# Kernel tuning notes

Measured on AMD Instinct MI355X. Metric: run time of the kernel, lower is better.

## Reference

```python
"""Bidirectional hybrid encoder trunk: DEPTH post-norm (DeepNorm) layers, each with
parallel head groups (2-D neighbourhood attention heads + chunked spatial-gating heads)
sharing one combined input projection and one output projection, followed by a
hierarchical (top-1 group, top-2 expert) mixture of SwiGLU experts.

Inputs : x (BATCH, SEQ, D_MODEL) float32 plus per-layer stacked parameters (leading DEPTH axis).
Output : (BATCH, SEQ, D_MODEL).
"""
import jax, jax.numpy as jnp
from jax import lax
import numpy as np

D_MODEL = 1024
BATCH = 4
SEQ = 4096
DEPTH = 4

GRID_W = 64
NA_HEADS = 8
NA_HEAD_DIM = 64
NA_WIN_ROWS = 8
NA_WIN_COLS = 16
D_NA = NA_HEADS * NA_HEAD_DIM
SGU_GROUPS = 8
SGU_GROUP_DIM = 64
SGU_CHUNK = 128
D_SGU = SGU_GROUPS * SGU_GROUP_DIM
D_MIX = D_NA + D_SGU
D_IN = 3 * D_NA + 2 * D_SGU
MOE_GROUPS = 4
MOE_EXPERTS_PER_GROUP = 4
MOE_EXPERTS = MOE_GROUPS * MOE_EXPERTS_PER_GROUP
MOE_TOP_K = 2
D_EXPERT = 256
DEEPNORM_ALPHA = (2 * DEPTH) ** 0.25
DEEPNORM_BETA = (8 * DEPTH) ** -0.25
LN_EPS = 1e-5


def layer_norm(x, g, b):
    xf = x.astype(jnp.float32)
    mu = jnp.mean(xf, axis=-1, keepdims=True)
    xc = xf - mu
    var = jnp.mean(jnp.square(xc), axis=-1, keepdims=True)
    y = xc * lax.rsqrt(var + LN_EPS) * g.astype(jnp.float32) + b.astype(jnp.float32)
    return y.astype(x.dtype)


def rms_norm(x, g):
    xf = x.astype(jnp.float32)
    y = xf * lax.rsqrt(jnp.mean(jnp.square(xf), axis=-1, keepdims=True) + LN_EPS)
    return (y * g.astype(jnp.float32)).astype(x.dtype)


def neighbourhood_attention(q, k, v, rel_bias):
    """q, k, v: (B, T, H, Dh) (q pre-scaled); rel_bias: (H, 2*NA_WIN_ROWS-1, 2*NA_WIN_COLS-1).
    Each token at grid (r, c) attends to a kh x kw window of grid neighbours, the window
    clamped inside the grid. Keys/values are gathered per query grid row (64 queries)."""
    B, T, H, Dh = q.shape
    rows = T // GRID_W
    kh = min(NA_WIN_ROWS, rows)
    kw = NA_WIN_COLS
    qg = q.reshape(B, rows, GRID_W, H, Dh)
    kg = k.reshape(B, rows, GRID_W, H, Dh)
    vg = v.reshape(B, rows, GRID_W, H, Dh)
    cols = np.arange(GRID_W)
    col_start = np.clip(cols - kw // 2, 0, GRID_W - kw)
    col_idx = col_start[:, None] + np.arange(kw)[None, :]
    dc = jnp.asarray(col_idx - cols[:, None], jnp.int32)
    row_start = np.clip(np.arange(rows) - kh // 2, 0, rows - kh)

    def one_row(args):
        r, rs = args
        q_r = lax.dynamic_index_in_dim(qg, r, axis=1, keepdims=False)
        k_r = lax.dynamic_slice_in_dim(kg, rs, kh, axis=1)
        v_r = lax.dynamic_slice_in_dim(vg, rs, kh, axis=1)
        k_n = k_r[:, :, col_idx]
        v_n = v_r[:, :, col_idx]
        dr = rs + jnp.arange(kh, dtype=jnp.int32) - r
        bias = rel_bias[:, dr[None, :, None] + (NA_WIN_ROWS - 1),
                        dc[:, None, :] + (NA_WIN_COLS - 1)]
        s = jnp.einsum('bchd,bicjhd->bhcij', q_r, k_n)
        logits = s.astype(jnp.float32) + bias.astype(jnp.float32)
        p = jax.nn.softmax(logits.reshape(B, H, GRID_W, kh * kw), axis=-1)
        p = p.reshape(B, H, GRID_W, kh, kw).astype(v.dtype)
        return jnp.einsum('bhcij,bicjhd->bchd', p, v_n)

    out = lax.map(one_row, (jnp.arange(rows, dtype=jnp.int32),
                            jnp.asarray(row_start, jnp.int32)))
    return jnp.transpose(out, (1, 0, 2, 3, 4)).reshape(B, T, H * Dh)


def spatial_gating(u, vs, ln_g, ln_b, w_s, b_s):
    """gMLP spatial gating unit over chunks of SGU_CHUNK positions, one 128x128 position
    mixing matrix per channel group (full matrix: bidirectional).
    u, vs: (B, T, D_SGU); w_s: (G, P, P); b_s: (G, P)."""
    B, T, _ = u.shape
    n_chunks = T // SGU_CHUNK
    vg = vs.reshape(B, T, SGU_GROUPS, SGU_GROUP_DIM)
    vg = layer_norm(vg, ln_g.reshape(SGU_GROUPS, SGU_GROUP_DIM), ln_b.reshape(SGU_GROUPS, SGU_GROUP_DIM))
    vg = vg.reshape(B, n_chunks, SGU_CHUNK, SGU_GROUPS, SGU_GROUP_DIM)
    mixed = jnp.einsum('gpq,bnqgd->bnpgd', w_s, vg) + jnp.transpose(b_s)[:, :, None]
    return u * mixed.reshape(B, T, D_SGU)


def hierarchical_moe(h, w_rg, b_rg, w_re, b_re, w_gate, w_up, w_down):
    """Two-level routing: top-1 expert group (weighted by its softmax probability),
    then top-2 experts within that group (softmax over the two selected logits).
    h: (B, T, D). Experts are SwiGLU MLPs of width D_EXPERT."""
    B, T, D = h.shape
    hf = h.reshape(B * T, D)
    g_logits = (hf @ w_rg).astype(jnp.float32) + b_rg.astype(jnp.float32)
    p_group = jax.nn.softmax(g_logits, axis=-1)
    g_star = jnp.argmax(g_logits, axis=-1)
    gate_group = jnp.take_along_axis(p_group, g_star[:, None], axis=1)
    e_logits = ((hf @ w_re).astype(jnp.float32) + b_re.astype(jnp.float32)
                ).reshape(B * T, MOE_GROUPS, MOE_EXPERTS_PER_GROUP)
    e_sel = jnp.take_along_axis(e_logits, g_star[:, None, None], axis=1)[:, 0]
    top_vals, top_idx = lax.top_k(e_sel, MOE_TOP_K)
    top_w = jax.nn.softmax(top_vals, axis=-1)
    within = jnp.sum(jax.nn.one_hot(top_idx, MOE_EXPERTS_PER_GROUP, dtype=jnp.float32)
                     * top_w[..., None], axis=1)
    combine = (jax.nn.one_hot(g_star, MOE_GROUPS, dtype=jnp.float32)[:, :, None]
               * within[:, None, :] * gate_group[:, :, None]).reshape(B * T, MOE_EXPERTS)
    combine = combine.astype(h.dtype)
    y = jnp.zeros_like(hf)
    for e in range(MOE_EXPERTS):
        act = jax.nn.silu(hf @ w_gate[e]) * (hf @ w_up[e])
        y = y + combine[:, e:e + 1] * (act @ w_down[e])
    return y.reshape(B, T, D)


def setup_inputs(seed: int = 0) -> dict:
    key = jax.random.key(seed)
    ks = jax.random.split(key, 20)
    f32 = jnp.float32
    nrm = lambda k, shape, s: jax.random.normal(k, shape, f32) * s
    x = jax.random.normal(ks[0], (BATCH, SEQ, D_MODEL), f32)
    col_scale = jnp.concatenate([jnp.ones((2 * D_NA,), f32),
                                 jnp.full((D_NA,), DEEPNORM_BETA, f32),
                                 jnp.ones((2 * D_SGU,), f32)])
    w_in = nrm(ks[1], (DEPTH, D_MODEL, D_IN), D_MODEL ** -0.5) * col_scale
    w_out = nrm(ks[2], (DEPTH, D_MIX, D_MODEL), DEEPNORM_BETA * D_MIX ** -0.5)
    na_rel_bias = nrm(ks[3], (DEPTH, NA_HEADS, 2 * NA_WIN_ROWS - 1, 2 * NA_WIN_COLS - 1), 0.02)
    sgu_ln_g = 1.0 + nrm(ks[4], (DEPTH, D_SGU), 0.02)
    sgu_ln_b = nrm(ks[5], (DEPTH, D_SGU), 0.02)
    sgu_w = nrm(ks[6], (DEPTH, SGU_GROUPS, SGU_CHUNK, SGU_CHUNK), SGU_CHUNK ** -0.5)
    sgu_b = 1.0 + nrm(ks[7], (DEPTH, SGU_GROUPS, SGU_CHUNK), 0.02)
    mix_norm_g = 1.0 + nrm(ks[8], (DEPTH, D_MIX), 0.02)
    ln1_g = 1.0 + nrm(ks[9], (DEPTH, D_MODEL), 0.02)
    ln1_b = nrm(ks[10], (DEPTH, D_MODEL), 0.02)
    router_group_w = nrm(ks[11], (DEPTH, D_MODEL, MOE_GROUPS), D_MODEL ** -0.5)
    router_group_b = nrm(ks[12], (DEPTH, MOE_GROUPS), 0.01)
    router_expert_w = nrm(ks[13], (DEPTH, D_MODEL, MOE_EXPERTS), D_MODEL ** -0.5)
    router_expert_b = nrm(ks[14], (DEPTH, MOE_EXPERTS), 0.01)
    expert_w_gate = nrm(ks[15], (DEPTH, MOE_EXPERTS, D_MODEL, D_EXPERT), DEEPNORM_BETA * D_MODEL ** -0.5)
    expert_w_up = nrm(ks[16], (DEPTH, MOE_EXPERTS, D_MODEL, D_EXPERT), DEEPNORM_BETA * D_MODEL ** -0.5)
    expert_w_down = nrm(ks[17], (DEPTH, MOE_EXPERTS, D_EXPERT, D_MODEL), DEEPNORM_BETA * D_EXPERT ** -0.5)
    ln2_g = 1.0 + nrm(ks[18], (DEPTH, D_MODEL), 0.02)
    ln2_b = nrm(ks[19], (DEPTH, D_MODEL), 0.02)
    return {"x": x, "w_in": w_in, "w_out": w_out, "na_rel_bias": na_rel_bias,
            "sgu_ln_g": sgu_ln_g, "sgu_ln_b": sgu_ln_b, "sgu_w": sgu_w, "sgu_b": sgu_b,
            "mix_norm_g": mix_norm_g, "ln1_g": ln1_g, "ln1_b": ln1_b,
            "router_group_w": router_group_w, "router_group_b": router_group_b,
            "router_expert_w": router_expert_w, "router_expert_b": router_expert_b,
            "expert_w_gate": expert_w_gate, "expert_w_up": expert_w_up,
            "expert_w_down": expert_w_down, "ln2_g": ln2_g, "ln2_b": ln2_b}


def reference(x, w_in, w_out, na_rel_bias, sgu_ln_g, sgu_ln_b, sgu_w, sgu_b, mix_norm_g,
              ln1_g, ln1_b, router_group_w, router_group_b, router_expert_w, router_expert_b,
              expert_w_gate, expert_w_up, expert_w_down, ln2_g, ln2_b):
    B, T, _ = x.shape
    splits = [D_NA, 2 * D_NA, 3 * D_NA, 3 * D_NA + D_SGU]
    for l in range(DEPTH):
        proj = jnp.einsum('btd,de->bte', x, w_in[l])
        q, k, v, u, vs = jnp.split(proj, splits, axis=-1)
        q = q.reshape(B, T, NA_HEADS, NA_HEAD_DIM) * (NA_HEAD_DIM ** -0.5)
        k = k.reshape(B, T, NA_HEADS, NA_HEAD_DIM)
        v = v.reshape(B, T, NA_HEADS, NA_HEAD_DIM)
        a_out = neighbourhood_attention(q, k, v, na_rel_bias[l])
        s_out = spatial_gating(jax.nn.gelu(u), jax.nn.gelu(vs), sgu_ln_g[l], sgu_ln_b[l],
                               sgu_w[l], sgu_b[l])
        mixed = jnp.concatenate([rms_norm(a_out, mix_norm_g[l, :D_NA]),
                                 rms_norm(s_out, mix_norm_g[l, D_NA:])], axis=-1)
        mix_out = jnp.einsum('bte,ed->btd', mixed, w_out[l])
        x = layer_norm(DEEPNORM_ALPHA * x + mix_out, ln1_g[l], ln1_b[l])
        moe_out = hierarchical_moe(x, router_group_w[l], router_group_b[l],
                                   router_expert_w[l], router_expert_b[l],
                                   expert_w_gate[l], expert_w_up[l], expert_w_down[l])
        x = layer_norm(DEEPNORM_ALPHA * x + moe_out, ln2_g[l], ln2_b[l])
    return x
```

## Files before the change

kernel.hip:

```cpp
#include <hip/hip_runtime.h>
#include <hip/hip_cooperative_groups.h>
#include <stdint.h>
#include <cstdio>
namespace cg = cooperative_groups;

#ifndef MEGA
#define MEGA 1
#endif
#define DUP_PH 0

typedef unsigned short bf16_t;
typedef short bf16x8 __attribute__((ext_vector_type(8)));
typedef float f32x4 __attribute__((ext_vector_type(4)));
typedef unsigned u32x4 __attribute__((ext_vector_type(4)));
typedef unsigned u32x2 __attribute__((ext_vector_type(2)));

#define NTOK 16384
#define LN_EPS 1e-5f
#define ALPHA 1.681792830507429f
#define NCONV_ITEMS 3985
#define SMEM_BYTES 69632

struct Params {
  const float *x, *w_in, *w_out, *rel_bias, *sgu_ln_g, *sgu_ln_b, *sgu_w, *sgu_b, *mix_g, *ln1_g, *ln1_b,
// ... 176 lines not shown
    const float* src = p.sgu_w + (size_t)l * 131072 + (size_t)j * 8192 + threadIdx.x * 32;
    bf16_t* dst = p.Wsgu + (size_t)j * 8192 + threadIdx.x * 32;
#pragma unroll
    for (int q = 0; q < 4; ++q) {
      const float4 a = *(const float4*)(src + q * 8), b = *(const float4*)(src + q * 8 + 4);
      u32x4 v; v.x = cvt_pk_bf16(a.x, a.y); v.y = cvt_pk_bf16(a.z, a.w); v.z = cvt_pk_bf16(b.x, b.y); v.w = cvt_pk_bf16(b.z, b.w);
      *(u32x4*)(dst + q * 8) = v;
    }
  }
}

__device__ void p1_tile(const Params& p, int l, int t, unsigned char* smem) {
  const int x_ = t & 7, j_ = t >> 3, rd_ = j_ >> 6, lb_ = j_ & 63;
  const int mt = (rd_ < 4) ? (x_ * 16 + (rd_ & 1) * 8 + (lb_ & 7)) : (x_ * 16 + (lb_ & 15));
  const int nt = (rd_ < 4) ? ((rd_ >> 1) * 8 + (lb_ >> 3)) : (16 + (lb_ >> 4));
  const int type = nt >> 2;
  const bool swapped = (type == 2) || (type == 4);
  const int tid = otid(), lane = tid & 63, wid = tid >> 6, wr = wid >> 1, wc = wid & 1;
  const int srow = tid >> 3, sch = tid & 7, qi = lane & 15, g = lane >> 4;
  const bf16_t* A = p.xb + (size_t)(mt * 128 + srow) * 1024 + sch * 8;
  const bf16_t* B = p.Wt_in + (size_t)(nt * 128 + srow) * 1024 + sch * 8;
  f32x4 acc[4][4];
  ZERO_ACC(acc);
  gemm_main(smem, A, A + 32 * 1024, A + 64 * 1024, A + 96 * 1024, B, B + 32 * 1024, B + 64 * 1024, B + 96 * 1024, 16, -1, swapped, acc, NoMid());
  if (!swapped) {
#pragma unroll
    for (int i = 0; i < 4; ++i) {
      const int m = mt * 128 + wr * 64 + i * 16 + qi;
#pragma unroll
      for (int j = 0; j < 4; ++j) {
        const int n = nt * 128 + wc * 64 + j * 16 + 4 * g;
        f32x4 v = acc[i][j];
        if (type == 0) v *= 0.125f;
        if (type == 3) { v[0] = gelu_tanh(v[0]); v[1] = gelu_tanh(v[1]); v[2] = gelu_tanh(v[2]); v[3] = gelu_tanh(v[3]); }
        bf16_t* dst = (type == 3) ? (p.ub + (size_t)m * 512 + (n - 1536)) : (p.qk + (size_t)m * 1024 + n);
        store_bf16x4(dst, v[0], v[1], v[2], v[3]);
      }
    }
  } else {
    const int bidx = (mt * 128) >> 12, tokbase = (mt * 128) & 4095;
    bf16_t* dstb = (type == 2) ? p.vT : p.vnT;
    const int fbase = (type == 2) ? 1024 : 2048;
    if (type == 4) {
#pragma unroll
      for (int i = 0; i < 4; ++i)
#pragma unroll
        for (int j = 0; j < 4; ++j)
#pragma unroll
          for (int r = 0; r < 4; ++r) acc[i][j][r] = gelu_tanh(acc[i][j][r]);
      float gam[4], bet[4];
#pragma unroll
      for (int i = 0; i < 4; ++i) {
        const int f = nt * 128 + wr * 64 + i * 16 + qi - 2048;
        gam[i] = p.sgu_ln_g[l * 512 + f]; bet[i] = p.sgu_ln_b[l * 512 + f];
      }
#pragma unroll
      for (int j = 0; j < 4; ++j)
#pragma unroll
        for (int r = 0; r < 4; ++r) {
          float s1 = acc[0][j][r] + acc[1][j][r] + acc[2][j][r] + acc[3][j][r];
          s1 = row16_sum(s1);
          const float mu = s1 * (1.0f / 64.0f);
          float s2 = 0.f;
#pragma unroll
          for (int i = 0; i < 4; ++i) { const float d = acc[i][j][r] - mu; s2 += d * d; }
          s2 = row16_sum(s2);
          const float rstd = rsqrtf(s2 * (1.0f / 64.0f) + LN_EPS);
#pragma unroll
          for (int i = 0; i < 4; ++i) acc[i][j][r] = (acc[i][j][r] - mu) * rstd * gam[i] + bet[i];
        }
    }
#pragma unroll
    for (int i = 0; i < 4; ++i) {
      const int f = nt * 128 + wr * 64 + i * 16 + qi - fbase;
#pragma unroll
      for (int j = 0; j < 4; ++j) {
        const int tok = tokbase + wc * 64 + j * 16 + 4 * g;
        store_bf16x4(dstb + ((size_t)(bidx * 512 + f)) * 4096 + tok, acc[i][j][0], acc[i][j][1], acc[i][j][2], acc[i][j][3]);
      }
    }
  }
}

__device__ void attn_item(const Params& p, int l, int it, unsigned char* smem) {
  const int h = it & 7, br = it >> 3, r = br & 63, b = br >> 6;
  const int rs = min(max(r - 4, 0), 56);
  const int tid = otid(), lane = tid & 63, w = tid >> 6, qi = lane & 15, g = lane >> 4;
  unsigned char* Kb = smem;
  unsigned char* Vb = smem + 32768;
  float* sbias = (float*)(smem + 32768 + 33792);
  const int c0 = (w == 0) ? 0 : (w == 1) ? 8 : (w == 2) ? 24 : 32;
  const int cq = 16 * w + qi, cs = min(max(cq - 8, 0), 48);
  const size_t tokq = (size_t)b * 4096 + r * 64 + cq;
  const int krow = tid >> 3, kch = tid & 7;
  const int ksoff = krow * 128 + ((kch ^ ((krow >> 1) & 7)) << 4);
  const bf16_t* kg = p.qk + ((size_t)b * 4096 + rs * 64 + krow) * 1024 + 512 + h * 64 + kch * 8;
  const int vd = tid >> 5, vc = tid & 31;
  const int vsoff = vd * 528 + vc * 16;
  const bf16_t* vg = p.vT + ((size_t)(b * 512 + h * 64 + vd)) * 4096 + rs * 64 + vc * 8;
  u32x4 st[8];
  __syncthreads();
  for (int i = tid; i < 465; i += 256) sbias[i] = p.rel_bias[(size_t)(l * 8 + h) * 465 + i];
#pragma unroll
  for (int i = 0; i < 8; ++i) st[i] = *(const u32x4*)(kg + (size_t)(32 * i) * 1024);
#pragma unroll
  for (int i = 0; i < 8; ++i) *(u32x4*)(Kb + ksoff + i * 4096) = st[i];
  bf16x8 qf0 = *(const bf16x8*)(p.qk + tokq * 1024 + h * 64 + g * 8);
  bf16x8 qf1 = *(const bf16x8*)(p.qk + tokq * 1024 + h * 64 + 32 + g * 8);
  __syncthreads();
#pragma unroll
  for (int i = 0; i < 8; ++i) st[i] = *(const u32x4*)(kg + (size_t)(256 + 32 * i) * 1024);
  f32x4 s[8][2];
#pragma unroll
  for (int jh = 0; jh < 2; ++jh) {
#pragma unroll
    for (int jj = 0; jj < 4; ++jj)
#pragma unroll
      for (int ch = 0; ch < 2; ++ch) {
        const int kl = jj * 64 + c0 + 16 * ch + qi;
        const int sw = (kl >> 1) & 7;
        const bf16x8 kf0 = *(const bf16x8*)(Kb + kl * 128 + (((0 + g) ^ sw) << 4));
        const bf16x8 kf1 = *(const bf16x8*)(Kb + kl * 128 + (((4 + g) ^ sw) << 4));
        f32x4 a = {0.f, 0.f, 0.f, 0.f};
        a = __builtin_amdgcn_mfma_f32_16x16x32_bf16(kf0, qf0, a, 0, 0, 0);
        a = __builtin_amdgcn_mfma_f32_16x16x32_bf16(kf1, qf1, a, 0, 0, 0);
        s[jh * 4 + jj][ch] = a;
      }
    if (jh == 0) {
      __syncthreads();
#pragma unroll
      for (int i = 0; i < 8; ++i) *(u32x4*)(Kb + ksoff + i * 4096) = st[i];
#pragma unroll
      for (int i = 0; i < 8; ++i) st[i] = *(const u32x4*)(vg + (size_t)(8 * i) * 4096);
      __syncthreads();
    }
  }
#pragma unroll
  for (int i = 0; i < 8; ++i) *(u32x4*)(Vb + vsoff + i * 8 * 528) = st[i];
#pragma unroll
  for (int i = 0; i < 8; ++i) st[i] = *(const u32x4*)(vg + (size_t)(8 * i) * 4096 + 256);
  float mx = -1e30f;
#pragma unroll
  for (int j = 0; j < 8; ++j)
#pragma unroll
    for (int ch = 0; ch < 2; ++ch)
#pragma unroll
      for (int rg = 0; rg < 4; ++rg) {
        const int kc = c0 + 16 * ch + 4 * g + rg;
        const bool valid = (kc >= cs) && (kc < cs + 16);
        const int bidx = valid ? ((rs + j - r + 7) * 31 + (kc - cq) + 15) : 0;
        const float v = valid ? (s[j][ch][rg] + sbias[bidx]) : -1e30f;
        s[j][ch][rg] = v;
        mx = fmaxf(mx, v);
      }
  mx = fmaxf(mx, __shfl_xor(mx, 16)); mx = fmaxf(mx, __shfl_xor(mx, 32));
  float sum = 0.f;
#pragma unroll
  for (int j = 0; j < 8; ++j)
#pragma unroll
    for (int ch = 0; ch < 2; ++ch)
#pragma unroll
      for (int rg = 0; rg < 4; ++rg) { const float e = __expf(s[j][ch][rg] - mx); s[j][ch][rg] = e; sum += e; }
  sum += __shfl_xor(sum, 16); sum += __shfl_xor(sum, 32);
  const float inv = 1.0f / sum;
  bf16x8 pf[8];
#pragma unroll
  for (int j = 0; j < 8; ++j) {
    u32x4 pw;
    pw.x = cvt_pk_bf16(s[j][0][0], s[j][0][1]); pw.y = cvt_pk_bf16(s[j][0][2], s[j][0][3]);
    pw.z = cvt_pk_bf16(s[j][1][0], s[j][1][1]); pw.w = cvt_pk_bf16(s[j][1][2], s[j][1][3]);
    pf[j] = __builtin_bit_cast(bf16x8, pw);
  }
  f32x4 o[4];
#pragma unroll
  for (int dt = 0; dt < 4; ++dt) o[dt] = (f32x4){0.f, 0.f, 0.f, 0.f};
  __syncthreads();
#pragma unroll
  for (int jh = 0; jh < 2; ++jh) {
#pragma unroll
    for (int jj = 0; jj < 4; ++jj)
#pragma unroll
      for (int dt = 0; dt < 4; ++dt) {
        const unsigned char* vp = Vb + (dt * 16 + qi) * 528 + (jj * 64 + c0 + 4 * g) * 2;
        const u32x2 lo = *(const u32x2*)vp, hi = *(const u32x2*)(vp + 32);
        u32x4 vw; vw.x = lo.x; vw.y = lo.y; vw.z = hi.x; vw.w = hi.y;
        o[dt] = __builtin_amdgcn_mfma_f32_16x16x32_bf16(__builtin_bit_cast(bf16x8, vw), pf[jh * 4 + jj], o[dt], 0, 0, 0);
      }
    if (jh == 0) {
      __syncthreads();
#pragma unroll
      for (int i = 0; i < 8; ++i) *(u32x4*)(Vb + vsoff + i * 8 * 528) = st[i];
      __syncthreads();
    }
  }
  float sq = 0.f;
#pragma unroll
  for (int dt = 0; dt < 4; ++dt) {
    o[dt] *= inv;
    sq += o[dt][0] * o[dt][0] + o[dt][1] * o[dt][1] + o[dt][2] * o[dt][2] + o[dt][3] * o[dt][3];
    store_bf16x4(p.mixed + tokq * 1024 + h * 64 + dt * 16 + 4 * g, o[dt][0], o[dt][1], o[dt][2], o[dt][3]);
  }
  sq += __shfl_xor(sq, 16); sq += __shfl_xor(sq, 32);
  if (g == 0) p.ssq[tokq * 16 + h] = sq;
}

__device__ void sgu_item(const Params& p, int l, int it, unsigned char* smem) {
  const int grp = it & 7, bc = it >> 3, chunk = bc & 31, b = bc >> 5;
  const int tid = otid(), lane = tid & 63, w = tid >> 6, qi = lane & 15, g = lane >> 4;
  const int p0 = 32 * w;
  const int wbase = __builtin_amdgcn_readfirstlane(w) * 1024;
  const int lc = ((tid & 15) ^ ((tid >> 4) & 15)) << 3;
  const bf16_t* wsrc = p.Wsgu + ((size_t)(grp * 128 + (tid >> 4))) * 128 + lc;
  const bf16_t* vsrc = p.vnT + ((size_t)(b * 512 + grp * 64 + (tid >> 4))) * 4096 + chunk * 128 + lc;
  __syncthreads();
#pragma unroll
  for (int i = 0; i < 8; ++i) GLDS16(wsrc + (size_t)(16 * i) * 128, smem + i * 4096 + wbase);
#pragma unroll
  for (int i = 0; i < 4; ++i) GLDS16(vsrc + (size_t)(16 * i) * 4096, smem + 32768 + i * 4096 + wbase);
  asm volatile("s_waitcnt vmcnt(0)" ::: "memory");
  __syncthreads();
  f32x4 acc[2][4];
#pragma unroll
  for (int mt = 0; mt < 2; ++mt)
#pragma unroll
    for (int nt = 0; nt < 4; ++nt) acc[mt][nt] = (f32x4){0.f, 0.f, 0.f, 0.f};
#pragma unroll
  for (int ks = 0; ks < 4; ++ks) {
    const int co = ((ks * 4 + g) ^ qi) << 4;
    bf16x8 wf[2], vf[4];
#pragma unroll
    for (int mt = 0; mt < 2; ++mt) wf[mt] = *(const bf16x8*)(smem + (p0 + 16 * mt + qi) * 256 + co);
#pragma unroll
    for (int nt = 0; nt < 4; ++nt) vf[nt] = *(const bf16x8*)(smem + 32768 + (16 * nt + qi) * 256 + co);
#pragma unroll
    for (int mt = 0; mt < 2; ++mt)
#pragma unroll
      for (int nt = 0; nt < 4; ++nt) acc[mt][nt] = __builtin_amdgcn_mfma_f32_16x16x32_bf16(vf[nt], wf[mt], acc[mt][nt], 0, 0, 0);
  }
#pragma unroll
  for (int mt = 0; mt < 2; ++mt) {
    const int pp = p0 + 16 * mt + qi;
    const size_t tok = (size_t)b * 4096 + chunk * 128 + pp;
    const float bias = p.sgu_b[(size_t)(l * 8 + grp) * 128 + pp];
    float sq = 0.f;
#pragma unroll
    for (int nt = 0; nt < 4; ++nt) {
      const int d = 16 * nt + 4 * g;
      const u32x2 uu = *(const u32x2*)(p.ub + tok * 512 + grp * 64 + d);
      const float u0 = __uint_as_float(uu.x << 16), u1 = __uint_as_float(uu.x & 0xffff0000u);
      const float u2 = __uint_as_float(uu.y << 16), u3 = __uint_as_float(uu.y & 0xffff0000u);
      const float v0 = u0 * (acc[mt][nt][0] + bias), v1 = u1 * (acc[mt][nt][1] + bias);
      const float v2 = u2 * (acc[mt][nt][2] + bias), v3 = u3 * (acc[mt][nt][3] + bias);
      sq += v0 * v0 + v1 * v1 + v2 * v2 + v3 * v3;
      store_bf16x4(p.mixed + tok * 1024 + 512 + grp * 64 + d, v0, v1, v2, v3);
    }
    sq += __shfl_xor(sq, 16); sq += __shfl_xor(sq, 32);
    if (g == 0) p.ssq[tok * 16 + 8 + grp] = sq;
  }
}

__device__ void p3_tile(const Params& p, int l, int t, unsigned char* smem) {
  const int x_ = t & 7, j_ = t >> 3, rd_ = j_ >> 6, lb_ = j_ & 63;
  const int mt = x_ * 16 + rd_ * 8 + (lb_ & 7), nt = lb_ >> 3;
  const int tid = otid(), lane = tid & 63, wid = tid >> 6, wr = wid >> 1, wc = wid & 1;
  const int srow = tid >> 3, sch = tid & 7, qi = lane & 15, g = lane >> 4;
  const bf16_t* A = p.mixed + (size_t)(mt * 128 + srow) * 1024 + sch * 8;
  const bf16_t* B = p.Wt_out + (size_t)(nt * 128 + srow) * 1024 + sch * 8;
  MidScale mid; float rss[4];
#pragma unroll
  for (int i = 0; i < 4; ++i) {
    const int m = mt * 128 + wr * 64 + i * 16 + qi;
    const float4 a0 = *(const float4*)(p.ssq + (size_t)m * 16), a1 = *(const float4*)(p.ssq + (size_t)m * 16 + 4);
    const float4 b0 = *(const float4*)(p.ssq + (size_t)m * 16 + 8), b1 = *(const float4*)(p.ssq + (size_t)m * 16 + 12);
    const float sa = (a0.x + a0.y + a0.z + a0.w) + (a1.x + a1.y + a1.z + a1.w);
    const float sb = (b0.x + b0.y + b0.z + b0.w) + (b1.x + b1.y + b1.z + b1.w);
    const float ra = rsqrtf(sa * (1.0f / 512.0f) + LN_EPS), rb = rsqrtf(sb * (1.0f / 512.0f) + LN_EPS);
    mid.s[i] = ra / rb; rss[i] = rb;
  }
  f32x4 acc[4][4];
  ZERO_ACC(acc);
  gemm_main(smem, A, A + 32 * 1024, A + 64 * 1024, A + 96 * 1024, B, B + 32 * 1024, B + 64 * 1024, B + 96 * 1024, 16, 8, false, acc, mid);
#pragma unroll
  for (int i = 0; i < 4; ++i) {
    const int m = mt * 128 + wr * 64 + i * 16 + qi;
#pragma unroll
    for (int j = 0; j < 4; ++j) {
// ... 285 lines not shown
    const float rstd = rsqrtf(wave_sum(s2) * (1.0f / 1024.0f) + LN_EPS);
#pragma unroll
    for (int q = 0; q < 4; ++q) {
      const int c = q * 256 + lane * 4;
      float4 o;
      o.x = (hv[q * 4 + 0] - mu) * rstd * gg[q].x + bb[q].x; o.y = (hv[q * 4 + 1] - mu) * rstd * gg[q].y + bb[q].y;
      o.z = (hv[q * 4 + 2] - mu) * rstd * gg[q].z + bb[q].z; o.w = (hv[q * 4 + 3] - mu) * rstd * gg[q].w + bb[q].w;
      if (l == 3) *(float4*)(p.out + (size_t)tok * 1024 + c) = o;
      else store_bf16x4(p.xb + (size_t)tok * 1024 + c, o.x, o.y, o.z, o.w);
    }
  }
}

#define XB_TMO      128
#define XB_XCNT(j)  (256  + 64 * (j))
#define XB_XSUB(j)  (1280 + 64 * (j))
#define XB_XGEN(j)  (2304 + 64 * (j))
#define XB_TOP      3328
#define XB_TOPGEN   3392
#define XCD_BAR_WORDS 3456
#define XB_SPIN_CAP (1u << 22)
__device__ __forceinline__ unsigned xb_ld(unsigned* p) { return __hip_atomic_load(p, __ATOMIC_RELAXED, __HIP_MEMORY_SCOPE_AGENT); }
__device__ __forceinline__ unsigned xb_add(unsigned* p, unsigned v) { return __hip_atomic_fetch_add(p, v, __ATOMIC_RELAXED, __HIP_MEMORY_SCOPE_AGENT); }
__device__ __forceinline__ unsigned xb_xcc_id() { return (unsigned)__builtin_amdgcn_s_getreg((3 << 11) | 20) & 0xFu; }
#define XB_SPIN(cond, bar) do { unsigned _sp = 0; while (cond) { __builtin_amdgcn_s_sleep(1); \
    if ((++_sp & 255u) == 0u) { if (xb_ld(&(bar)[XB_TMO])) break; if (_sp > XB_SPIN_CAP) { atomicAdd(&(bar)[XB_TMO], 1u); break; } } } } while (0)
struct XcdBarrier { unsigned* bar; unsigned x; volatile unsigned* st; };
__device__ __forceinline__ XcdBarrier xcd_barrier_post(unsigned* bar, volatile unsigned* st) {
  XcdBarrier b; b.bar = bar; b.x = xb_xcc_id(); b.st = st;
  if (threadIdx.x == 0) (void)xb_add(&bar[XB_XCNT(b.x)], 1u);
  return b;
}
__device__ __forceinline__ void xcd_barrier_complete(unsigned* bar, unsigned x, unsigned& nloc, unsigned& nx) {
  const unsigned G = gridDim.x;
  unsigned sum, cnt, mine, sp = 0u;
  for (;;) {
    sum = 0u; cnt = 0u; mine = 0u;
#pragma unroll
    for (unsigned j = 0; j < 16; ++j) { const unsigned c = xb_ld(&bar[XB_XCNT(j)]); sum += c; cnt += (c > 0u) ? 1u : 0u; mine = (j == x) ? c : mine; }
    if (sum == G) break;
    __builtin_amdgcn_s_sleep(1);
    if ((++sp & 255u) == 0u) { if (xb_ld(&bar[XB_TMO])) break; if (sp > XB_SPIN_CAP) { atomicAdd(&bar[XB_TMO], 1u); break; } }
  }
  nloc = mine > 0u ? mine : 1u; nx = cnt > 0u ? cnt : 1u;
}
__device__ __forceinline__ void xcd_barrier(const XcdBarrier& b) {
  asm volatile("s_waitcnt vmcnt(0)" ::: "memory");
  __syncthreads();
  if (threadIdx.x == 0) {
    unsigned* bar = b.bar;
    __builtin_amdgcn_s_waitcnt(0);
    unsigned nloc = b.st[0], nx = b.st[1];
    if (nloc == 0u) { xcd_barrier_complete(bar, b.x, nloc, nx); b.st[0] = nloc; b.st[1] = nx; }
    const unsigned old = xb_add(&bar[XB_XSUB(b.x)], 1u);
    const unsigned gen = old / nloc;
    if (old + 1u == (gen + 1u) * nloc) {
      __builtin_amdgcn_fence(__ATOMIC_RELEASE, "agent");
      asm volatile("s_waitcnt vmcnt(0)" ::: "memory");
      const unsigned og = xb_add(&bar[XB_TOP], 1u);
      const unsigned tg = og / nx;
      if (og + 1u == (tg + 1u) * nx) xb_add(&bar[XB_TOPGEN], 1u);
      else XB_SPIN(xb_ld(&bar[XB_TOPGEN]) == tg, bar);
      __builtin_amdgcn_fence(__ATOMIC_ACQUIRE, "agent");
      xb_add(&bar[XB_XGEN(b.x)], 1u);
      asm volatile("s_waitcnt vmcnt(0)" ::: "memory");
    } else {
      XB_SPIN(xb_ld(&bar[XB_XGEN(b.x)]) == gen, bar);
      __builtin_amdgcn_fence(__ATOMIC_ACQUIRE, "agent");
      asm volatile("s_waitcnt vmcnt(0)" ::: "memory");
    }
  }
  __syncthreads();
}

__device__ __forceinline__ void run_phase(const Params& p, int ph, int l, int bid, int nblk, unsigned char* smem, float* sbias) {
  switch (ph) {
    case 0: {
      if (bid == 0 && threadIdx.x < 64) p.counts[threadIdx.x] = 0;
      conv_x(p, bid, nblk);
      for (int it = bid; it < NCONV_ITEMS; it += nblk) conv_item(p, 0, it, smem);
    } break;
    case 1: for (int t = bid; t < 2560; t += nblk) p1_tile(p, l, t, smem); break;
    case 2:
      for (int it = bid; it < 3072; it += nblk) {
        if (it < 2048) attn_item(p, l, it, smem); else sgu_item(p, l, it - 2048, smem);
      }
      break;
    case 3: for (int t = bid; t < 1024; t += nblk) p3_tile(p, l, t, smem); break;
    case 4: for (int it = bid; it < NTOK / 32; it += nblk) p4_batch(p, l, it, smem); break;
    case 5: { const int mtot = moe_total_mtiles(p.counts + l * 16), nt = ((mtot + 7) >> 3) * 32; for (int t = bid; t < nt; t += nblk) p5_tile(p, l, t, mtot, smem); } break;
    case 6: { const int mtot = moe_total_mtiles(p.counts + l * 16), nt = ((mtot + 7) >> 3) * 64; for (int t = bid; t < nt; t += nblk) p6_tile(p, l, t, mtot, smem); } break;
    case 7: {
      { const int nw = nblk * 4; int tok = bid * 4 + (threadIdx.x >> 6);
        for (; tok + 3 * nw < NTOK; tok += 4 * nw) p7_tokens<4>(p, l, tok, nw);
        for (; tok < NTOK; tok += nw) p7_tokens<1>(p, l, tok, nw); }
      if (l < 3) for (int it = bid; it < NCONV_ITEMS; it += nblk) conv_item(p, l + 1, it, smem);
    } break;
  }
}

template <int PH>
__global__ void __launch_bounds__(256, 2) phase_kernel(Params p, int l) {
  __shared__ __attribute__((aligned(16))) unsigned char smem[SMEM_BYTES];
  run_phase(p, PH, l, blockIdx.x, gridDim.x, smem, (float*)smem);
}

#if MEGA
__global__ void __launch_bounds__(256, 2) mega_kernel(Params p) {
  __shared__ __attribute__((aligned(16))) unsigned char smem[SMEM_BYTES];
  __shared__ uint4 xb_words;
  float* sbias = (float*)smem;
  cg::grid_group grid = cg::this_grid();
  const int bid = blockIdx.x, nblk = gridDim.x;
  if (threadIdx.x == 0) xb_words = make_uint4(0u, 0u, 0u, 0u);
  __syncthreads();
  XcdBarrier xb = xcd_barrier_post(p.bar, (volatile unsigned*)&xb_words);
  run_phase(p, 0, 0, bid, nblk, smem, sbias);
  if (p.never) grid.sync();
  xcd_barrier(xb);
#pragma unroll 1
  for (int l = 0; l < 4; ++l) {
#pragma unroll 1
    for (int ph = 1; ph <= 7; ++ph) {
      run_phase(p, ph, l, bid, nblk, smem, sbias);
#if DUP_PH
      if (ph == DUP_PH) { xcd_barrier(xb); run_phase(p, ph, l, bid, nblk, smem, sbias); }
#endif
      if (!(l == 3 && ph == 7)) xcd_barrier(xb);
    }
  }
}
#endif

extern "C" void kernel_launch(void* const* d_in, const int* in_sizes, int n_in, void* d_out, int out_size, void* d_ws,
                              size_t ws_size, hipStream_t stream) {
  Params p{};
  p.x = (const float*)d_in[0]; p.w_in = (const float*)d_in[1]; p.w_out = (const float*)d_in[2]; p.rel_bias = (const float*)d_in[3];
  p.sgu_ln_g = (const float*)d_in[4]; p.sgu_ln_b = (const float*)d_in[5]; p.sgu_w = (const float*)d_in[6]; p.sgu_b = (const float*)d_in[7];
  p.mix_g = (const float*)d_in[8]; p.ln1_g = (const float*)d_in[9]; p.ln1_b = (const float*)d_in[10];
  p.rg_w = (const float*)d_in[11]; p.rg_b = (const float*)d_in[12]; p.re_w = (const float*)d_in[13]; p.re_b = (const float*)d_in[14];
  p.w_gate = (const float*)d_in[15]; p.w_up = (const float*)d_in[16]; p.w_down = (const float*)d_in[17];
  p.ln2_g = (const float*)d_in[18]; p.ln2_b = (const float*)d_in[19];
  p.out = (float*)d_out;
  unsigned char* w = (unsigned char*)d_ws;
  size_t o = 0;
  auto take = [&](size_t bytes) { unsigned char* r = w + o; o += (bytes + 255) & ~(size_t)255; return r; };
  p.Wt_in = (bf16_t*)take((size_t)2560 * 1024 * 2);
  p.Wt_out = (bf16_t*)take((size_t)1024 * 1024 * 2);
  p.Wgu = (bf16_t*)take((size_t)16 * 512 * 1024 * 2);
  p.Wdn = (bf16_t*)take((size_t)16 * 1024 * 256 * 2);
  p.Wsgu = (bf16_t*)take((size_t)8 * 128 * 128 * 2);
  p.xb = (bf16_t*)take((size_t)NTOK * 1024 * 2);
  p.x1 = (float*)take((size_t)NTOK * 1024 * 4);
  unsigned char* r1 = take((size_t)NTOK * 2560 * 2);
  p.qk = (bf16_t*)r1;
  p.vT = (bf16_t*)(r1 + (size_t)NTOK * 1024 * 2);
  p.ub = (bf16_t*)(r1 + (size_t)NTOK * 1536 * 2);
  p.vnT = (bf16_t*)(r1 + (size_t)NTOK * 2048 * 2);
  p.y = (bf16_t*)r1;
  p.hb = (bf16_t*)r1;
  unsigned char* r2 = take((size_t)NTOK * 1024 * 2);
  p.mixed = (bf16_t*)r2;
  p.act = (bf16_t*)r2;
  p.ssq = (float*)take((size_t)NTOK * 16 * 4);
  p.wlist = (float*)take((size_t)16 * NTOK * 4);
  p.list = (int*)take((size_t)16 * NTOK * 4);
  p.tokinfo = (int*)take((size_t)NTOK * 4 * 4);
  p.counts = (int*)take(256);
  p.Wr_eh = (bf16_t*)take(16384 * 2); p.Wr_el = (bf16_t*)take(16384 * 2);
// ... 31 lines not shown
```

Before: 2.083 ms.

## Software-pipeline neighbourhood attention items, prefetching next item's K during PV

Turns the per-item attention function into a persistent loop per block. Each iteration issues global loads of all K data for the next item while the current item's PV matmul runs, so load latency is hidden across items. The relative-bias loads also go into registers before the barrier. The phase-2 item split changes: each block first runs every attention item assigned to it, then its SGU items, instead of interleaving over one index range of 3072. This adds 32 more vector registers for the second staging buffer, which may cut occupancy, and the new split may change load balance across blocks.

Measured after the change: 2.061 ms. No clear change (-1.1%).

```diff
diff --git a/kernel.hip b/kernel.hip
--- a/kernel.hip
+++ b/kernel.hip
@@ -282,126 +282,139 @@
   }
 }
 
-__device__ void attn_item(const Params& p, int l, int it, unsigned char* smem) {
-  const int h = it & 7, br = it >> 3, r = br & 63, b = br >> 6;
-  const int rs = min(max(r - 4, 0), 56);
+__device__ void attn_phase(const Params& p, int l, int bid, int nblk, unsigned char* smem) {
   const int tid = otid(), lane = tid & 63, w = tid >> 6, qi = lane & 15, g = lane >> 4;
   unsigned char* Kb = smem;
   unsigned char* Vb = smem + 32768;
   float* sbias = (float*)(smem + 32768 + 33792);
   const int c0 = (w == 0) ? 0 : (w == 1) ? 8 : (w == 2) ? 24 : 32;
   const int cq = 16 * w + qi, cs = min(max(cq - 8, 0), 48);
-  const size_t tokq = (size_t)b * 4096 + r * 64 + cq;
   const int krow = tid >> 3, kch = tid & 7;
   const int ksoff = krow * 128 + ((kch ^ ((krow >> 1) & 7)) << 4);
-  const bf16_t* kg = p.qk + ((size_t)b * 4096 + rs * 64 + krow) * 1024 + 512 + h * 64 + kch * 8;
   const int vd = tid >> 5, vc = tid & 31;
   const int vsoff = vd * 528 + vc * 16;
-  const bf16_t* vg = p.vT + ((size_t)(b * 512 + h * 64 + vd)) * 4096 + rs * 64 + vc * 8;
-  u32x4 st[8];
-  __syncthreads();
-  for (int i = tid; i < 465; i += 256) sbias[i] = p.rel_bias[(size_t)(l * 8 + h) * 465 + i];
-#pragma unroll
-  for (int i = 0; i < 8; ++i) st[i] = *(const u32x4*)(kg + (size_t)(32 * i) * 1024);
-#pragma unroll
-  for (int i = 0; i < 8; ++i) *(u32x4*)(Kb + ksoff + i * 4096) = st[i];
-  bf16x8 qf0 = *(const bf16x8*)(p.qk + tokq * 1024 + h * 64 + g * 8);
-  bf16x8 qf1 = *(const bf16x8*)(p.qk + tokq * 1024 + h * 64 + 32 + g * 8);
-  __syncthreads();
-#pragma unroll
-  for (int i = 0; i < 8; ++i) st[i] = *(const u32x4*)(kg + (size_t)(256 + 32 * i) * 1024);
-  f32x4 s[8][2];
-#pragma unroll
-  for (int jh = 0; jh < 2; ++jh) {
-#pragma unroll
-    for (int jj = 0; jj < 4; ++jj)
-#pragma unroll
-      for (int ch = 0; ch < 2; ++ch) {
-        const int kl = jj * 64 + c0 + 16 * ch + qi;
-        const int sw = (kl >> 1) & 7;
-        const bf16x8 kf0 = *(const bf16x8*)(Kb + kl * 128 + (((0 + g) ^ sw) << 4));
-        const bf16x8 kf1 = *(const bf16x8*)(Kb + kl * 128 + (((4 + g) ^ sw) << 4));
-        f32x4 a = {0.f, 0.f, 0.f, 0.f};
-        a = __builtin_amdgcn_mfma_f32_16x16x32_bf16(kf0, qf0, a, 0, 0, 0);
-        a = __builtin_amdgcn_mfma_f32_16x16x32_bf16(kf1, qf1, a, 0, 0, 0);
-        s[jh * 4 + jj][ch] = a;
+  u32x4 st[8], st2[8];
+#define ATT_ISSUE_K(it_)                                                                                              \
+  do {                                                                                                                \
+    const int h_ = (it_) & 7, br_ = (it_) >> 3, r_ = br_ & 63, b_ = br_ >> 6, rs_ = min(max(r_ - 4, 0), 56);          \
+    const bf16_t* kg_ = p.qk + ((size_t)b_ * 4096 + rs_ * 64 + krow) * 1024 + 512 + h_ * 64 + kch * 8;                \
+    _Pragma("unroll") for (int i = 0; i < 8; ++i) st[i] = *(const u32x4*)(kg_ + (size_t)(32 * i) * 1024);            \
+    _Pragma("unroll") for (int i = 0; i < 8; ++i) st2[i] = *(const u32x4*)(kg_ + (size_t)(256 + 32 * i) * 1024);     \
+  } while (0)
+  int it = bid;
+  if (it < 2048) ATT_ISSUE_K(it);
+  while (it < 2048) {
+    const int h = it & 7, br = it >> 3, r = br & 63, b = br >> 6;
+    const int rs = min(max(r - 4, 0), 56);
+    const size_t tokq = (size_t)b * 4096 + r * 64 + cq;
+    const bf16_t* vg = p.vT + ((size_t)(b * 512 + h * 64 + vd)) * 4096 + rs * 64 + vc * 8;
+    const float rb0 = p.rel_bias[(size_t)(l * 8 + h) * 465 + tid];
+    const float rb1 = p.rel_bias[(size_t)(l * 8 + h) * 465 + min(tid + 256, 464)];
+    bf16x8 qf0 = *(const bf16x8*)(p.qk + tokq * 1024 + h * 64 + g * 8);
+    bf16x8 qf1 = *(const bf16x8*)(p.qk + tokq * 1024 + h * 64 + 32 + g * 8);
+    __syncthreads();
+    sbias[tid] = rb0;
+    if (tid + 256 < 465) sbias[tid + 256] = rb1;
+#pragma unroll
+    for (int i = 0; i < 8; ++i) *(u32x4*)(Kb + ksoff + i * 4096) = st[i];
+#pragma unroll
+    for (int i = 0; i < 8; ++i) st[i] = *(const u32x4*)(vg + (size_t)(8 * i) * 4096);
+    __syncthreads();
+    f32x4 s[8][2];
+#pragma unroll
+    for (int jh = 0; jh < 2; ++jh) {
+#pragma unroll
+      for (int jj = 0; jj < 4; ++jj)
+#pragma unroll
+        for (int ch = 0; ch < 2; ++ch) {
+          const int kl = jj * 64 + c0 + 16 * ch + qi;
+          const int sw = (kl >> 1) & 7;
+          const bf16x8 kf0 = *(const bf16x8*)(Kb + kl * 128 + (((0 + g) ^ sw) << 4));
+          const bf16x8 kf1 = *(const bf16x8*)(Kb + kl * 128 + (((4 + g) ^ sw) << 4));
+          f32x4 a = {0.f, 0.f, 0.f, 0.f};
+          a = __builtin_amdgcn_mfma_f32_16x16x32_bf16(kf0, qf0, a, 0, 0, 0);
+          a = __builtin_amdgcn_mfma_f32_16x16x32_bf16(kf1, qf1, a, 0, 0, 0);
+          s[jh * 4 + jj][ch] = a;
+        }
+      if (jh == 0) {
+        __syncthreads();
+#pragma unroll
+        for (int i = 0; i < 8; ++i) *(u32x4*)(Kb + ksoff + i * 4096) = st2[i];
+#pragma unroll
+        for (int i = 0; i < 8; ++i) st2[i] = *(const u32x4*)(vg + (size_t)(8 * i) * 4096 + 256);
+        __syncthreads();
       }
-    if (jh == 0) {
-      __syncthreads();
-#pragma unroll
-      for (int i = 0; i < 8; ++i) *(u32x4*)(Kb + ksoff + i * 4096) = st[i];
-#pragma unroll
-      for (int i = 0; i < 8; ++i) st[i] = *(const u32x4*)(vg + (size_t)(8 * i) * 4096);
-      __syncthreads();
-    }
-  }
-#pragma unroll
-  for (int i = 0; i < 8; ++i) *(u32x4*)(Vb + vsoff + i * 8 * 528) = st[i];
-#pragma unroll
-  for (int i = 0; i < 8; ++i) st[i] = *(const u32x4*)(vg + (size_t)(8 * i) * 4096 + 256);
-  float mx = -1e30f;
-#pragma unroll
-  for (int j = 0; j < 8; ++j)
-#pragma unroll
-    for (int ch = 0; ch < 2; ++ch)
-#pragma unroll
-      for (int rg = 0; rg < 4; ++rg) {
-        const int kc = c0 + 16 * ch + 4 * g + rg;
-        const bool valid = (kc >= cs) && (kc < cs + 16);
-        const int bidx = valid ? ((rs + j - r + 7) * 31 + (kc - cq) + 15) : 0;
-        const float v = valid ? (s[j][ch][rg] + sbias[bidx]) : -1e30f;
-        s[j][ch][rg] = v;
-        mx = fmaxf(mx, v);
+    }
+#pragma unroll
+    for (int i = 0; i < 8; ++i) *(u32x4*)(Vb + vsoff + i * 8 * 528) = st[i];
+    float mx = -1e30f;
+#pragma unroll
+    for (int j = 0; j < 8; ++j)
+#pragma unroll
+      for (int ch = 0; ch < 2; ++ch)
+#pragma unroll
+        for (int rg = 0; rg < 4; ++rg) {
+          const int kc = c0 + 16 * ch + 4 * g + rg;
+          const bool valid = (kc >= cs) && (kc < cs + 16);
+          const int bidx = valid ? ((rs + j - r + 7) * 31 + (kc - cq) + 15) : 0;
+          const float v = valid ? (s[j][ch][rg] + sbias[bidx]) : -1e30f;
+          s[j][ch][rg] = v;
+          mx = fmaxf(mx, v);
+        }
+    mx = fmaxf(mx, __shfl_xor(mx, 16)); mx = fmaxf(mx, __shfl_xor(mx, 32));
+    float sum = 0.f;
+#pragma unroll
+    for (int j = 0; j < 8; ++j)
+#pragma unroll
+      for (int ch = 0; ch < 2; ++ch)
+#pragma unroll
+        for (int rg = 0; rg < 4; ++rg) { const float e = __expf(s[j][ch][rg] - mx); s[j][ch][rg] = e; sum += e; }
+    sum += __shfl_xor(sum, 16); sum += __shfl_xor(sum, 32);
+    const float inv = 1.0f / sum;
+    bf16x8 pf[8];
+#pragma unroll
+    for (int j = 0; j < 8; ++j) {
+      u32x4 pw;
+      pw.x = cvt_pk_bf16(s[j][0][0], s[j][0][1]); pw.y = cvt_pk_bf16(s[j][0][2], s[j][0][3]);
+      pw.z = cvt_pk_bf16(s[j][1][0], s[j][1][1]); pw.w = cvt_pk_bf16(s[j][1][2], s[j][1][3]);
+      pf[j] = __builtin_bit_cast(bf16x8, pw);
+    }
+    f32x4 o[4];
+#pragma unroll
+    for (int dt = 0; dt < 4; ++dt) o[dt] = (f32x4){0.f, 0.f, 0.f, 0.f};
+    const int itn = it + nblk;
+    __syncthreads();
+#pragma unroll
+    for (int jh = 0; jh < 2; ++jh) {
+#pragma unroll
+      for (int jj = 0; jj < 4; ++jj)
+#pragma unroll
+        for (int dt = 0; dt < 4; ++dt) {
+          const unsigned char* vp = Vb + (dt * 16 + qi) * 528 + (jj * 64 + c0 + 4 * g) * 2;
+          const u32x2 lo = *(const u32x2*)vp, hi = *(const u32x2*)(vp + 32);
+          u32x4 vw; vw.x = lo.x; vw.y = lo.y; vw.z = hi.x; vw.w = hi.y;
+          o[dt] = __builtin_amdgcn_mfma_f32_16x16x32_bf16(__builtin_bit_cast(bf16x8, vw), pf[jh * 4 + jj], o[dt], 0, 0, 0);
+        }
+      if (jh == 0) {
+        __syncthreads();
+#pragma unroll
+        for (int i = 0; i < 8; ++i) *(u32x4*)(Vb + vsoff + i * 8 * 528) = st2[i];
+        if (itn < 2048) ATT_ISSUE_K(itn);
+        __syncthreads();
       }
-  mx = fmaxf(mx, __shfl_xor(mx, 16)); mx = fmaxf(mx, __shfl_xor(mx, 32));
-  float sum = 0.f;
-#pragma unroll
-  for (int j = 0; j < 8; ++j)
-#pragma unroll
-    for (int ch = 0; ch < 2; ++ch)
-#pragma unroll
-      for (int rg = 0; rg < 4; ++rg) { const float e = __expf(s[j][ch][rg] - mx); s[j][ch][rg] = e; sum += e; }
-  sum += __shfl_xor(sum, 16); sum += __shfl_xor(sum, 32);
-  const float inv = 1.0f / sum;
-  bf16x8 pf[8];
-#pragma unroll
-  for (int j = 0; j < 8; ++j) {
-    u32x4 pw;
-    pw.x = cvt_pk_bf16(s[j][0][0], s[j][0][1]); pw.y = cvt_pk_bf16(s[j][0][2], s[j][0][3]);
-    pw.z = cvt_pk_bf16(s[j][1][0], s[j][1][1]); pw.w = cvt_pk_bf16(s[j][1][2], s[j][1][3]);
-    pf[j] = __builtin_bit_cast(bf16x8, pw);
-  }
-  f32x4 o[4];
-#pragma unroll
-  for (int dt = 0; dt < 4; ++dt) o[dt] = (f32x4){0.f, 0.f, 0.f, 0.f};
-  __syncthreads();
-#pragma unroll
-  for (int jh = 0; jh < 2; ++jh) {
-#pragma unroll
-    for (int jj = 0; jj < 4; ++jj)
-#pragma unroll
-      for (int dt = 0; dt < 4; ++dt) {
-        const unsigned char* vp = Vb + (dt * 16 + qi) * 528 + (jj * 64 + c0 + 4 * g) * 2;
-        const u32x2 lo = *(const u32x2*)vp, hi = *(const u32x2*)(vp + 32);
-        u32x4 vw; vw.x = lo.x; vw.y = lo.y; vw.z = hi.x; vw.w = hi.y;
-        o[dt] = __builtin_amdgcn_mfma_f32_16x16x32_bf16(__builtin_bit_cast(bf16x8, vw), pf[jh * 4 + jj], o[dt], 0, 0, 0);
-      }
-    if (jh == 0) {
-      __syncthreads();
-#pragma unroll
-      for (int i = 0; i < 8; ++i) *(u32x4*)(Vb + vsoff + i * 8 * 528) = st[i];
-      __syncthreads();
-    }
-  }
-  float sq = 0.f;
-#pragma unroll
-  for (int dt = 0; dt < 4; ++dt) {
-    o[dt] *= inv;
-    sq += o[dt][0] * o[dt][0] + o[dt][1] * o[dt][1] + o[dt][2] * o[dt][2] + o[dt][3] * o[dt][3];
-    store_bf16x4(p.mixed + tokq * 1024 + h * 64 + dt * 16 + 4 * g, o[dt][0], o[dt][1], o[dt][2], o[dt][3]);
-  }
-  sq += __shfl_xor(sq, 16); sq += __shfl_xor(sq, 32);
-  if (g == 0) p.ssq[tokq * 16 + h] = sq;
+    }
+    float sq = 0.f;
+#pragma unroll
+    for (int dt = 0; dt < 4; ++dt) {
+      o[dt] *= inv;
+      sq += o[dt][0] * o[dt][0] + o[dt][1] * o[dt][1] + o[dt][2] * o[dt][2] + o[dt][3] * o[dt][3];
+      store_bf16x4(p.mixed + tokq * 1024 + h * 64 + dt * 16 + 4 * g, o[dt][0], o[dt][1], o[dt][2], o[dt][3]);
+    }
+    sq += __shfl_xor(sq, 16); sq += __shfl_xor(sq, 32);
+    if (g == 0) p.ssq[tokq * 16 + h] = sq;
+    it = itn;
+  }
+#undef ATT_ISSUE_K
 }
 
 __device__ void sgu_item(const Params& p, int l, int it, unsigned char* smem) {
@@ -853,9 +866,8 @@
     } break;
     case 1: for (int t = bid; t < 2560; t += nblk) p1_tile(p, l, t, smem); break;
     case 2:
-      for (int it = bid; it < 3072; it += nblk) {
-        if (it < 2048) attn_item(p, l, it, smem); else sgu_item(p, l, it - 2048, smem);
-      }
+      attn_phase(p, l, bid, nblk, smem);
+      for (int it = bid; it < 1024; it += nblk) sgu_item(p, l, it, smem);
       break;
     case 3: for (int t = bid; t < 1024; t += nblk) p3_tile(p, l, t, smem); break;
     case 4: for (int it = bid; it < NTOK / 32; it += nblk) p4_batch(p, l, it, smem); break;
```
